# Performance work log

Hardware: AMD Instinct MI355X
Metric: run time of the kernel (lower is better)

The kernel has to match this reference:

```python
import math
import jax
import jax.numpy as jnp
from jax import lax
import numpy as np

D_MODEL = 2048
BATCH = 8
SEQ = 2048
DEPTH = 2
DEC_BATCH = 128
DEC_SEQ = 1
PAST_LEN = 8192

MIX_WIDTH = D_MODEL
N_MEM = 256
MEM_HEADS = 4
MEM_HD = 128
MEM_Q_DIM = MEM_HEADS * MEM_HD
WINDOW = 128
SWA_HD = 64
SWA_Q_HEADS = (MIX_WIDTH - MEM_Q_DIM) // SWA_HD
SWA_KV_HEADS = 4
SWA_GROUP = SWA_Q_HEADS // SWA_KV_HEADS
SWA_Q_DIM = SWA_Q_HEADS * SWA_HD
SWA_KV_DIM = SWA_KV_HEADS * SWA_HD
N_BUCKETS = 32
MAX_DISTANCE = WINDOW
HG_DK = 128
HG_DV = 128
HG_HEADS = (MIX_WIDTH - MEM_Q_DIM) // HG_DV
HG_K_DIM = HG_HEADS * HG_DK
HG_V_DIM = HG_HEADS * HG_DV
HG_CHUNK = 64
N_SWA_LAYERS = (DEPTH + 1) // 2
N_HG_LAYERS = DEPTH // 2
SWA_SPLITS = (SWA_Q_DIM, SWA_KV_DIM, SWA_KV_DIM, MEM_Q_DIM, MIX_WIDTH)
HG_SPLITS = (HG_K_DIM, HG_K_DIM, HG_V_DIM, MEM_Q_DIM, MIX_WIDTH)
DEEPNORM_ALPHA = (2.0 * DEPTH) ** 0.25
DEEPNORM_BETA = (8.0 * DEPTH) ** -0.25
LN_EPS = 1e-5
RMS_EPS = 1e-6


def _split(u, sizes):
    offs = [int(o) for o in np.cumsum(sizes)[:-1]]
    return jnp.split(u, offs, axis=-1)


def _layer_norm(x, w, b):
    xf = x.astype(jnp.float32)
    mu = jnp.mean(xf, axis=-1, keepdims=True)
    var = jnp.mean(jnp.square(xf - mu), axis=-1, keepdims=True)
    y = (xf - mu) * lax.rsqrt(var + LN_EPS) * w.astype(jnp.float32) + b.astype(jnp.float32)
    return y.astype(x.dtype)


def _t5_bucket(d):
    n = jnp.maximum(d, 0)
    max_exact = N_BUCKETS // 2
    nf = jnp.maximum(n, 1).astype(jnp.float32)
    large = max_exact + (jnp.log(nf / max_exact) / math.log(MAX_DISTANCE / max_exact)
                         * (N_BUCKETS - max_exact)).astype(jnp.int32)
    large = jnp.minimum(large, N_BUCKETS - 1)
    return jnp.where(n < max_exact, n, large)


def _banded_attend(qb, kb, vb, d, valid, sinks, rel_bias):
    n, nq, nk = d.shape
    bias = rel_bias.astype(jnp.float32)[_t5_bucket(d)]
    bias = jnp.transpose(bias, (0, 3, 1, 2)).reshape(n, SWA_KV_HEADS, SWA_GROUP, nq, nk)
    mask = valid & (d >= 0) & (d < WINDOW)
    s = jnp.einsum('bnqhgd,bnkhd->bnhgqk', qb, kb).astype(jnp.float32) * (SWA_HD ** -0.5) + bias[None]
    s = jnp.where(mask[None, :, None, None], s, -jnp.inf)
    sink = sinks.astype(jnp.float32).reshape(1, 1, SWA_KV_HEADS, SWA_GROUP, 1, 1)
    m = jnp.maximum(jnp.max(s, axis=-1, keepdims=True), sink)
    p = jnp.exp(s - m)
    p = p / (jnp.sum(p, axis=-1, keepdims=True) + jnp.exp(sink - m))
    return jnp.einsum('bnhgqk,bnkhd->bnqhgd', p.astype(vb.dtype), vb)


def _swa_prompt(q, k, v, sinks, rel_bias):
    b, t = q.shape[:2]
    nb = t // WINDOW
    qb = q.reshape(b, nb, WINDOW, SWA_KV_HEADS, SWA_GROUP, SWA_HD)
    kc = k.reshape(b, nb, WINDOW, SWA_KV_HEADS, SWA_HD)
    vc = v.reshape(b, nb, WINDOW, SWA_KV_HEADS, SWA_HD)

    def prev(a):
        return jnp.pad(a, ((0, 0), (1, 0), (0, 0), (0, 0), (0, 0)))[:, :-1]

    kb = jnp.concatenate([prev(kc), kc], axis=2)
    vb = jnp.concatenate([prev(vc), vc], axis=2)
    blk = jnp.arange(nb)[:, None, None] * WINDOW
    qpos = blk + jnp.arange(WINDOW)[None, :, None]
    kpos = blk - WINDOW + jnp.arange(2 * WINDOW)[None, None, :]
    o = _banded_attend(qb, kb, vb, qpos - kpos, kpos >= 0, sinks, rel_bias)
    keep = min(WINDOW, t)
    return o.reshape(b, t, SWA_Q_DIM), k[:, t - keep:], v[:, t - keep:]


def _swa_sample(q, k, v, buf_k, buf_v, sinks, rel_bias):
    b, t = q.shape[:2]
    nbuf = buf_k.shape[1]
    kk = jnp.concatenate([buf_k.astype(k.dtype), k], axis=1)
    vv = jnp.concatenate([buf_v.astype(v.dtype), v], axis=1)
    qpos = PAST_LEN + jnp.arange(t)
    kpos = PAST_LEN - nbuf + jnp.arange(nbuf + t)
    d = (qpos[:, None] - kpos[None, :])[None]
    valid = (kpos >= 0)[None, None, :]
    qb = q.reshape(b, 1, t, SWA_KV_HEADS, SWA_GROUP, SWA_HD)
    o = _banded_attend(qb, kk[:, None], vv[:, None], d, valid, sinks, rel_bias)
    return o.reshape(b, t, SWA_Q_DIM), kk[:, -nbuf:], vv[:, -nbuf:]


def _hgrn2_chunked(q, k, v, logf, s0):
    b, t, h, dk = q.shape
    dv = v.shape[-1]
    c = HG_CHUNK if t % HG_CHUNK == 0 else t
    n = t // c

    def blocks(a):
        return jnp.moveaxis(a.reshape(b, n, c, h, a.shape[-1]), 1, 0)

    causal = jnp.tril(jnp.ones((c, c), dtype=bool))[None, :, :, None, None]

    def step(state, xs):
        qc, kc, vc, gc = xs
        g_cum = jnp.cumsum(gc, axis=1)
        diff = g_cum[:, :, None] - g_cum[:, None, :]
        decay = jnp.exp(jnp.where(causal, diff, -jnp.inf))
        scores = jnp.einsum('bthk,btshk,bshk->bhts', qc, decay, kc)
        o = (jnp.einsum('bhts,bshv->bthv', scores, vc)
             + jnp.einsum('bthk,bhkv->bthv', qc * jnp.exp(g_cum), state))
        g_last = g_cum[:, -1]
        k_dec = kc * jnp.exp(g_last[:, None] - g_cum)
        state = jnp.exp(g_last)[..., None] * state + jnp.einsum('bshk,bshv->bhkv', k_dec, vc)
        return state, o

    s_fin, o = lax.scan(step, s0, (blocks(q), blocks(k), blocks(v), blocks(logf)))
    return jnp.moveaxis(o, 0, 1).reshape(b, t, h, dv), s_fin


def _swa_proj(h, w_in):
    b, t = h.shape[:2]
    q, k, v, mq, g = _split(jnp.einsum('btd,de->bte', h, w_in), SWA_SPLITS)
    return (q.reshape(b, t, SWA_Q_HEADS, SWA_HD), k.reshape(b, t, SWA_KV_HEADS, SWA_HD),
            v.reshape(b, t, SWA_KV_HEADS, SWA_HD), mq, g)


def _hgrn_branch(h, w_in, lb, norm_w, s0):
    b, t = h.shape[:2]
    q, f, iv, mq, g = _split(jnp.einsum('btd,de->bte', h, w_in), HG_SPLITS)
    fg = lb[None, None, :] + (1.0 - lb[None, None, :]) * jax.nn.sigmoid(f.astype(jnp.float32))
    qh = jax.nn.silu(q.astype(jnp.float32)).reshape(b, t, HG_HEADS, HG_DK)
    kh = (1.0 - fg).reshape(b, t, HG_HEADS, HG_DK)
    gh = jnp.log(fg).reshape(b, t, HG_HEADS, HG_DK)
    vh = iv.astype(jnp.float32).reshape(b, t, HG_HEADS, HG_DV)
    o, s_new = _hgrn2_chunked(qh, kh, vh, gh, s0.astype(jnp.float32))
    o = o * lax.rsqrt(jnp.mean(jnp.square(o), axis=-1, keepdims=True) + RMS_EPS) \
        * norm_w.astype(jnp.float32).reshape(HG_HEADS, HG_DV)
    return o.reshape(b, t, HG_V_DIM).astype(h.dtype), s_new, mq, g


def _mem_attend(mq, mk, mv):
    s = jnp.einsum('bthd,bmhd->bhtm', mq, mk).astype(jnp.float32) * (MEM_HD ** -0.5)
    p = jax.nn.softmax(s, axis=-1)
    return jnp.einsum('bhtm,bmhd->bthd', p.astype(mv.dtype), mv)


def _finish(h, mix, mq, g, mk, mv, w_out_i, ln_w_i, ln_b_i):
    b, t = h.shape[:2]
    mem_o = _mem_attend(mq.reshape(b, t, MEM_HEADS, MEM_HD), mk.astype(mq.dtype), mv.astype(mq.dtype))
    branch = jnp.concatenate([mix.astype(h.dtype), mem_o.reshape(b, t, MEM_Q_DIM).astype(h.dtype)], axis=-1) \
        * jax.nn.silu(g)
    y = jnp.einsum('bte,ed->btd', branch, w_out_i)
    return _layer_norm(DEEPNORM_ALPHA * h + y, ln_w_i, ln_b_i)


def setup_inputs(seed: int = 0) -> dict:
    key = jax.random.key(seed)
    ks = jax.random.split(key, 20)

    def nrm(k, shape, scale=1.0):
        return jax.random.normal(k, shape, jnp.float32) * scale

    win_buf = min(WINDOW, PAST_LEN)
    d_in = D_MODEL ** -0.5
    return {
        'x_prompt': nrm(ks[0], (BATCH, SEQ, D_MODEL)),
        'x_sample': nrm(ks[1], (DEC_BATCH, DEC_SEQ, D_MODEL)),
        'cache_mem_k': nrm(ks[2], (DEPTH, DEC_BATCH, N_MEM, MEM_HEADS, MEM_HD)),
        'cache_mem_v': nrm(ks[3], (DEPTH, DEC_BATCH, N_MEM, MEM_HEADS, MEM_HD)),
        'cache_swa_k': nrm(ks[4], (N_SWA_LAYERS, DEC_BATCH, win_buf, SWA_KV_HEADS, SWA_HD)),
        'cache_swa_v': nrm(ks[5], (N_SWA_LAYERS, DEC_BATCH, win_buf, SWA_KV_HEADS, SWA_HD)),
        'state_hgrn': nrm(ks[6], (N_HG_LAYERS, DEC_BATCH, HG_HEADS, HG_DK, HG_DV), 0.5),
        'mem_prompt': nrm(ks[7], (BATCH, N_MEM, D_MODEL)),
        'rel_bias': nrm(ks[8], (N_BUCKETS, SWA_Q_HEADS), 0.5),
        'swa_w_in': nrm(ks[9], (N_SWA_LAYERS, D_MODEL, sum(SWA_SPLITS)), d_in),
        'swa_sinks': nrm(ks[10], (N_SWA_LAYERS, SWA_Q_HEADS), 0.5),
        'hg_w_in': nrm(ks[11], (N_HG_LAYERS, D_MODEL, sum(HG_SPLITS)), d_in),
        'hg_lb_logits': nrm(ks[12], (DEPTH, HG_K_DIM)),
        'hg_norm_w': 1.0 + nrm(ks[13], (N_HG_LAYERS, HG_V_DIM), 0.02),
        'w_mem_k': nrm(ks[14], (DEPTH, D_MODEL, MEM_Q_DIM), d_in),
        'w_mem_v': nrm(ks[15], (DEPTH, D_MODEL, MEM_Q_DIM), d_in),
        'w_out': nrm(ks[16], (DEPTH, MIX_WIDTH, D_MODEL), DEEPNORM_BETA * MIX_WIDTH ** -0.5),
        'ln_w': 1.0 + nrm(ks[17], (DEPTH, D_MODEL), 0.02),
        'ln_b': nrm(ks[18], (DEPTH, D_MODEL), 0.02),
    }


def reference(x_prompt, x_sample, cache_mem_k, cache_mem_v, cache_swa_k, cache_swa_v, state_hgrn, mem_prompt,
              rel_bias, swa_w_in, swa_sinks, hg_w_in, hg_lb_logits, hg_norm_w, w_mem_k, w_mem_v, w_out, ln_w, ln_b):
    lb_all = jnp.cumsum(jax.nn.softmax(hg_lb_logits.astype(jnp.float32), axis=0), axis=0)
    lb_all = lb_all - lb_all[0:1]
    bp = x_prompt.shape[0]
    hp, hs = x_prompt, x_sample
    mk_list, mv_list = [], []
    swa_kp, swa_vp, swa_ks, swa_vs = [], [], [], []
    hg_sp, hg_ss = [], []
    for i in range(DEPTH):
        mk_p = jnp.einsum('bmd,de->bme', mem_prompt, w_mem_k[i]).reshape(bp, N_MEM, MEM_HEADS, MEM_HD)
        mv_p = jnp.einsum('bmd,de->bme', mem_prompt, w_mem_v[i]).reshape(bp, N_MEM, MEM_HEADS, MEM_HD)
        mk_list.append(mk_p)
        mv_list.append(mv_p)
        j = i // 2
        if i % 2 == 0:
            q, k, v, mq, g = _swa_proj(hp, swa_w_in[j])
            mix, kw, vw = _swa_prompt(q, k, v, swa_sinks[j], rel_bias)
            hp = _finish(hp, mix, mq, g, mk_p, mv_p, w_out[i], ln_w[i], ln_b[i])
            swa_kp.append(kw)
            swa_vp.append(vw)
            q, k, v, mq, g = _swa_proj(hs, swa_w_in[j])
            mix, kw, vw = _swa_sample(q, k, v, cache_swa_k[j], cache_swa_v[j], swa_sinks[j], rel_bias)
            hs = _finish(hs, mix, mq, g, cache_mem_k[i], cache_mem_v[i], w_out[i], ln_w[i], ln_b[i])
            swa_ks.append(kw.astype(cache_swa_k.dtype))
            swa_vs.append(vw.astype(cache_swa_v.dtype))
        else:
            s0 = jnp.zeros((bp, HG_HEADS, HG_DK, HG_DV), jnp.float32)
            mix, s_new, mq, g = _hgrn_branch(hp, hg_w_in[j], lb_all[i], hg_norm_w[j], s0)
            hp = _finish(hp, mix, mq, g, mk_p, mv_p, w_out[i], ln_w[i], ln_b[i])
            hg_sp.append(s_new.astype(x_prompt.dtype))
# ... rest of the reference not shown
```

## Files before the change

### kernel.hip

```cpp
#include <hip/hip_runtime.h>
#include <hip/hip_cooperative_groups.h>
#include <cstdio>
#include <cstdint>
namespace cg = cooperative_groups;
namespace pg8 {
#define PG8_LAS __attribute__((address_space(3)))
typedef unsigned short bf16_t;
typedef short bf16x8 __attribute__((ext_vector_type(8)));
typedef float f32x4 __attribute__((ext_vector_type(4)));
typedef unsigned u32x4 __attribute__((ext_vector_type(4)));
constexpr int BM = 256, BK = 64, HALF = 128, HTB = HALF * BK * 2  , STAGE_BYTES = 8 * HTB, NXCD = 8, WGM = 8;

__host__ __device__ __forceinline__ int lds_byte(int r, int c) { const int st = (r >> 4) * 2 + (c >> 5), rr = r & 15, cc = c & 31, ob = rr * 64 + cc * 2; return st * 1024 + (ob ^ (((ob >> 9) & 1) << 5)); }
__host__ __device__ __forceinline__ void stage_rc(int b, int& R, int& C) { const int st = b / 1024, sb = b % 1024, swz = sb ^ (((sb >> 9) & 1) << 5); R = (st >> 1) * 16 + swz / 64; C = (st & 1) * 32 + (swz % 64) / 2; }
__host__ __device__ __forceinline__ int perm32(int rho) { const int n = rho >> 4, i = rho & 15; return 8 * (i >> 2) + 4 * n + (i & 3); }

struct Unit { int pm, pn; };
struct Gemm { const bf16_t* A; const bf16_t* Bt; int M, N, K; };

struct StaticOrder {
    int nM, nN, nwg, G, c;
    __host__ __device__ void init(int M, int N, int G_, int c_) { nM = M / BM; nN = N / BM; nwg = nM * nN; G = G_; c = c_; }
    __host__ __device__ bool next(int i, Unit& u) const {
        const long L = (long)i * G + c; if (L >= nwg) return false;
// ... 555 lines not shown
      for (int g = 0; g < 6; ++g) *(LAS f32x4*)(red + (jq * 24 + vkvh * 6 + g) * 64 + d4 * 4) = oa[g]; }
    __syncthreads();
    for (int i = F.tid; i < 1536; i += 512) { const int head = i >> 6, d = i & 63; float o = 0.f;
#pragma unroll
        for (int q8 = 0; q8 < 8; ++q8) o += red[(q8 * 24 + head) * 64 + d];
        const float g = bf2f(U0[row * N0 + 2560 + i]);
        BR[row * DM + i] = f2bf(o * pinv[head] * silu_f(g)); }
}
__device__ __forceinline__ void mem_sample_unit(Frame& F, int layer, int b, int h, const bf16* U, int ldu, int mq_col0, int gate_col0) {
    bf16* BR = (bf16*)(F.ws + WS_BR);
    LAS float* sc = (LAS float*)(F.lds + 73728 + 32768);
    LAS float* red = sc + 256;
    const size_t row = (size_t)(ROW_S + b);
    const float* mk = F.in[2] + ((size_t)layer * NDEC + b) * (256 * 512) + h * 128; const float* mv = F.in[3] + ((size_t)layer * NDEC + b) * (256 * 512) + h * 128;
    const int half = F.lane >> 5, l32 = F.lane & 31, w = F.wave;
    const v2u qraw = *(const v2u*)(U + row * ldu + mq_col0 + h * 128 + l32 * 4);
    unsigned short graw = 0; if (F.tid < 128) graw = U[row * ldu + gate_col0 + 1536 + h * 128 + F.tid];
    f32x4 kv[16];
#pragma unroll
    for (int i = 0; i < 16; ++i) kv[i] = __builtin_nontemporal_load((const f32x4*)(mk + (size_t)(32 * w + 2 * i + half) * 512 + l32 * 4));
    __syncthreads();
    { const float sc0 = 0.08838834764831845f;
      const f32x4 qq = (f32x4){__uint_as_float(qraw.x << 16), __uint_as_float(qraw.x & 0xffff0000u), __uint_as_float(qraw.y << 16), __uint_as_float(qraw.y & 0xffff0000u)} * sc0;
#pragma unroll
      for (int i = 0; i < 16; ++i) { float p = kv[i].x * qq.x + kv[i].y * qq.y + kv[i].z * qq.z + kv[i].w * qq.w;
          p += __shfl_xor(p, 1); p += __shfl_xor(p, 2); p += __shfl_xor(p, 4); p += __shfl_xor(p, 8); p += __shfl_xor(p, 16);
          if (l32 == 0) sc[32 * w + 2 * i + half] = p; } }
    f32x4 vv[16];
#pragma unroll
    for (int i = 0; i < 16; ++i) vv[i] = __builtin_nontemporal_load((const f32x4*)(mv + (size_t)(32 * w + 2 * i + half) * 512 + l32 * 4));
    __syncthreads();
    if (w == 0) { float s[4]; float mx = -INFINITY;
#pragma unroll
        for (int i = 0; i < 4; ++i) { s[i] = sc[64 * i + F.lane]; mx = fmaxf(mx, s[i]); }
        mx = wave_max(mx); float sum = 0.f;
#pragma unroll
        for (int i = 0; i < 4; ++i) { s[i] = __expf(s[i] - mx); sum += s[i]; }
        sum = wave_sum(sum); const float inv = 1.f / sum;
#pragma unroll
        for (int i = 0; i < 4; ++i) sc[64 * i + F.lane] = s[i] * inv; }
    __syncthreads();
    { f32x4 o4 = {0.f, 0.f, 0.f, 0.f};
#pragma unroll
      for (int i = 0; i < 16; ++i) o4 += vv[i] * sc[32 * w + 2 * i + half];
      o4.x += __shfl_xor(o4.x, 32); o4.y += __shfl_xor(o4.y, 32); o4.z += __shfl_xor(o4.z, 32); o4.w += __shfl_xor(o4.w, 32);
      if (half == 0) *(LAS f32x4*)(red + w * 128 + l32 * 4) = o4; }
    __syncthreads();
    if (F.tid < 128) { float o = 0.f;
#pragma unroll
        for (int i = 0; i < 8; ++i) o += red[i * 128 + F.tid];
        BR[row * DM + 1536 + h * 128 + F.tid] = f2bf(o * silu_f(bf2f(graw))); }
}
__device__ __forceinline__ void hgrn_sample_unit(Frame& F, int b, int h) {
    const bf16* U1 = (const bf16*)(F.ws + WS_U1); bf16* BR = (bf16*)(F.ws + WS_BR);
    LAS float* qs = (LAS float*)(F.lds + 73728 + 49152);
    LAS float* fk = qs + 128; LAS float* kk = fk + 128; LAS float* vv = kk + 128; LAS float* red = vv + 128;
    LAS float* tot = red + 2048;
    const size_t row = (size_t)(ROW_S + b);
    const float* S0 = F.in[6] + ((size_t)b * 12 + h) * 16384; float* So = F.out + O_HSS + ((size_t)b * 12 + h) * 16384;
    const int c4 = F.tid & 31, kr = F.tid >> 5;
    f32x4 s4[8];
#pragma unroll
    for (int i = 0; i < 8; ++i) s4[i] = __builtin_nontemporal_load((const f32x4*)(S0 + (kr + 16 * i) * 128 + c4 * 4));
    unsigned short graw = 0, qraw = 0, fraw = 0, vraw = 0;
    if (F.tid < 128) { graw = U1[row * N1 + 5120 + h * 128 + F.tid]; qraw = U1[row * N1 + h * 128 + F.tid]; fraw = U1[row * N1 + 1536 + h * 128 + F.tid]; }
    else if (F.tid < 256) vraw = U1[row * N1 + 3072 + h * 128 + F.tid - 128];
    __syncthreads();
    if (F.tid < 128) { const int k = F.tid; const float l0 = F.in[12][h * 128 + k], l1 = F.in[12][1536 + h * 128 + k]; const float lb = fast_rcp(1.f + __expf(l0 - l1));
        const float fg = lb + (1.f - lb) * sigmoid_f(bf2f(fraw)); qs[k] = silu_f(bf2f(qraw)); fk[k] = fg; kk[k] = 1.f - fg; }
    else if (F.tid < 256) vv[F.tid - 128] = bf2f(vraw);
    __syncthreads();
    { const f32x4 v4 = *(const LAS f32x4*)(vv + c4 * 4); f32x4 o4 = {0.f, 0.f, 0.f, 0.f};
#pragma unroll
      for (int i = 0; i < 8; ++i) { const int k = kr + 16 * i; const f32x4 sn = s4[i] * fk[k] + v4 * kk[k];
          __builtin_nontemporal_store(sn, (f32x4*)(So + k * 128 + c4 * 4)); o4 += sn * qs[k]; }
      *(LAS f32x4*)(red + kr * 128 + c4 * 4) = o4; }
    __syncthreads();
    float o = 0.f;
    if (F.tid < 128) {
#pragma unroll
        for (int i = 0; i < 16; ++i) o += red[i * 128 + F.tid];
        const float ss = wave_sum(o * o); if (F.lane == 0) tot[F.wave] = ss; }
    __syncthreads();
    if (F.tid < 128) { const float rstd = 1.f / sqrtf((tot[0] + tot[1]) * (1.f / 128.f) + 1e-6f); const int c = h * 128 + F.tid;
        BR[row * DM + c] = f2bf(o * rstd * F.in[13][c] * silu_f(bf2f(graw))); }
}

constexpr int HG_REC = 41472, HGR_QG = 0, HGR_KDT = 16384, HGR_AS = 32768, HGR_EGL = 40960;
constexpr int HG_QG = 0, HG_QT = 17408, HG_KT = 34816, HG_VS = 52224, HG_KDT = 69632, HG_AS = 88064, HG_SEG = 97280, HG_EGL = 99328, HG_PART = 99840;
__device__ __forceinline__ float row16_sum(float v) {
    int x = __builtin_bit_cast(int, v);
    v += __builtin_bit_cast(float, __builtin_amdgcn_update_dpp(0, x, 0xB1, 0xF, 0xF, false)); x = __builtin_bit_cast(int, v);
    v += __builtin_bit_cast(float, __builtin_amdgcn_update_dpp(0, x, 0x4E, 0xF, 0xF, false)); x = __builtin_bit_cast(int, v);
    v += __builtin_bit_cast(float, __builtin_amdgcn_update_dpp(0, x, 0x141, 0xF, 0xF, false)); x = __builtin_bit_cast(int, v);
    v += __builtin_bit_cast(float, __builtin_amdgcn_update_dpp(0, x, 0x140, 0xF, 0xF, false));
    return v;
}
__device__ __forceinline__ void hgrn_prep_phase(Frame& F) {
    const bf16* U1 = (const bf16*)(F.ws + WS_U1); unsigned char* HG = F.ws + WS_HG;
    LAS unsigned char* L = F.lds; LAS float* SEG = (LAS float*)(L + HG_SEG);
    const int tid = F.tid, lane = F.lane, w = F.wave, fr = lane & 15, fq = lane >> 4;
    const int k = tid & 127, tq = tid >> 7;
    const float L2E = 1.4426950408889634f;
    unsigned short nqr[16], nfr[16];
#define HGP_LOAD(id_) do { const int bh_ = (id_) >> 5, c_ = (id_) & 31, b_ = bh_ / 12, h_ = bh_ % 12; const size_t r0_ = (size_t)b_ * SEQ + c_ * 64 + tq * 16; \
        _Pragma("unroll") for (int i = 0; i < 16; ++i) { nqr[i] = __builtin_nontemporal_load(U1 + (r0_ + i) * N1 + h_ * 128 + k); nfr[i] = __builtin_nontemporal_load(U1 + (r0_ + i) * N1 + 1536 + h_ * 128 + k); } } while (0)
    int id = F.bid;
    if (id < NB * 12 * 32) HGP_LOAD(id);
    __syncthreads();
#pragma unroll 1
    for (; id < NB * 12 * 32; id += F.G) {
        const int bh = id >> 5, h = bh % 12;
        unsigned char* rec = HG + (size_t)id * HG_REC;
        float lbk; { const float l0 = F.in[12][h * 128 + k], l1 = F.in[12][1536 + h * 128 + k]; lbk = fast_rcp(1.f + __expf(l0 - l1)); }
        const float oml = 1.f - lbk;
        float gl[16], qv[16], kv[16]; float run = 0.f;
#pragma unroll
        for (int i = 0; i < 16; ++i) { const float f = bf2f(nfr[i]), q = bf2f(nqr[i]);
            const float sg = fast_rcp(1.f + __builtin_amdgcn_exp2f(-L2E * f)); const float fg = __builtin_fmaf(sg, oml, lbk);
            run += __builtin_amdgcn_logf(fg); gl[i] = run; kv[i] = 1.f - fg; qv[i] = q * fast_rcp(1.f + __builtin_amdgcn_exp2f(-L2E * q)); }
        SEG[tq * 128 + k] = run;
        if (id + F.G < NB * 12 * 32) HGP_LOAD(id + F.G);
        LDS_BARRIER();
        const float s0 = SEG[k], s1 = SEG[128 + k], s2 = SEG[256 + k], s3 = SEG[384 + k];
        const float gmid = s0 + s1, glast = gmid + s2 + s3;
        const float basem = ((tq == 0) ? 0.f : (tq == 1) ? s0 : (tq == 2) ? gmid : gmid + s2) - gmid;
        const float egm = __builtin_amdgcn_exp2f(gmid), eglm = __builtin_amdgcn_exp2f(glast - gmid);
        if (tq == 0) *(float*)(rec + HGR_EGL + 4 * k) = __builtin_amdgcn_exp2f(glast);
        { unsigned kd[8];
#pragma unroll
          for (int i = 0; i < 16; ++i) { const int t = tq * 16 + i; const float x = __builtin_amdgcn_fmed3f(basem + gl[i], -115.f, 115.f);
              const float e1 = __builtin_amdgcn_exp2f(x), e2 = fast_rcp(e1); const float qt = qv[i] * e1, kt = kv[i] * e2;
              const unsigned pq = pk2(qt, qt * egm);
              *(LAS unsigned short*)(L + HG_QT + t * 272 + k * 2) = (unsigned short)(pq & 0xffffu);
              *(LAS unsigned short*)(L + HG_QG + t * 272 + k * 2) = (unsigned short)(pq >> 16);
              const unsigned pkk = pk2(kt, kt * eglm);
              *(LAS unsigned short*)(L + HG_KT + t * 272 + k * 2) = (unsigned short)(pkk & 0xffffu);
              if (i & 1) kd[i >> 1] |= (pkk & 0xffff0000u); else kd[i >> 1] = pkk >> 16; }
          *(LAS v4u*)(L + HG_KDT + k * 144 + tq * 32) = (v4u){kd[0], kd[1], kd[2], kd[3]};
          *(LAS v4u*)(L + HG_KDT + k * 144 + tq * 32 + 16) = (v4u){kd[4], kd[5], kd[6], kd[7]}; }
        LDS_BARRIER();
#pragma unroll
        for (int jj = 0; jj < 2; ++jj) { const int tile = 2 * w + jj, tt = tile >> 2, ts = tile & 3; f32x4 a = {0.f, 0.f, 0.f, 0.f};
            if (ts <= tt) {
#pragma unroll
                for (int ks = 0; ks < 4; ++ks) { const bf16x8 af = *(const LAS bf16x8*)(L + HG_QT + (16 * tt + fr) * 272 + (32 * ks + 8 * fq) * 2);
                    const bf16x8 bfv = *(const LAS bf16x8*)(L + HG_KT + (16 * ts + fr) * 272 + (32 * ks + 8 * fq) * 2);
                    a = __builtin_amdgcn_mfma_f32_16x16x32_bf16(af, bfv, a, 0, 0, 0); } }
#pragma unroll
            for (int r = 0; r < 4; ++r) { const int t = 16 * tt + 4 * fq + r, s = 16 * ts + fr; const float v = (ts <= tt && s <= t) ? a[r] : 0.f;
                *(LAS unsigned short*)(L + HG_AS + t * 144 + s * 2) = f2bf(v); } }
        LDS_BARRIER();
#pragma unroll
        for (int i = 0; i < 2; ++i) { const int p = tid + 512 * i; *(v4u*)(rec + HGR_QG + p * 16) = *(const LAS v4u*)(L + HG_QG + (p >> 4) * 272 + (p & 15) * 16); }
#pragma unroll
        for (int i = 0; i < 2; ++i) { const int p = tid + 512 * i; *(v4u*)(rec + HGR_KDT + p * 16) = *(const LAS v4u*)(L + HG_KDT + (p >> 3) * 144 + (p & 7) * 16); }
        { const int p = tid; *(v4u*)(rec + HGR_AS + p * 16) = *(const LAS v4u*)(L + HG_AS + (p >> 3) * 144 + (p & 7) * 16); }
        LDS_BARRIER();
    }
#undef HGP_LOAD
}
constexpr int HG_GT = 101888;
struct HgStage { v4u st[9]; f32x4 egl; };
__device__ __forceinline__ void hgs_load(HgStage& S, const unsigned char* HG, const bf16* U1, int b, int h, int cc, int tid) {
    typedef const __attribute__((address_space(1))) unsigned char* gp;
    gp rec = (gp)(HG + (size_t)cc * HG_REC); gp vb = (gp)(U1 + ((size_t)b * SEQ + cc * 64) * N1 + 3072 + h * 128);
    const unsigned o16 = (unsigned)tid * 16u, ov = ((unsigned)(tid >> 4) * N1 + (unsigned)(tid & 15) * 8u) * 2u;
    typedef const __attribute__((address_space(1))) v4u* g4; typedef const __attribute__((address_space(1))) f32x4* gf4;
    S.st[0] = __builtin_nontemporal_load((g4)(rec + HGR_QG + o16)); S.st[1] = __builtin_nontemporal_load((g4)(rec + HGR_QG + 8192 + o16));
    S.st[2] = __builtin_nontemporal_load((g4)(rec + HGR_KDT + o16)); S.st[3] = __builtin_nontemporal_load((g4)(rec + HGR_KDT + 8192 + o16));
    S.st[4] = __builtin_nontemporal_load((g4)(rec + HGR_AS + o16));
    S.st[5] = __builtin_nontemporal_load((g4)(vb + ov)); S.st[6] = __builtin_nontemporal_load((g4)(vb + (size_t)32 * N1 * 2 + ov));
    S.st[7] = __builtin_nontemporal_load((g4)(vb + 2048 * 2 + ov)); S.st[8] = __builtin_nontemporal_load((g4)(vb + (size_t)32 * N1 * 2 + 2048 * 2 + ov));
    if (tid < 32) S.egl = *(gf4)(rec + HGR_EGL + o16);
}
__device__ __forceinline__ void hgs_stage(const HgStage& S, LAS unsigned char* L, int tid) {
    const int r = tid >> 4, ch = tid & 15, r8 = tid >> 3, c8 = tid & 7;
    *(LAS v4u*)(L + HG_QG + r * 272 + ch * 16) = S.st[0]; *(LAS v4u*)(L + HG_QG + (32 + r) * 272 + ch * 16) = S.st[1];
    *(LAS v4u*)(L + HG_KDT + r8 * 144 + c8 * 16) = S.st[2]; *(LAS v4u*)(L + HG_KDT + (64 + r8) * 144 + c8 * 16) = S.st[3];
    *(LAS v4u*)(L + HG_AS + r8 * 144 + c8 * 16) = S.st[4];
    *(LAS v4u*)(L + HG_VS + r * 272 + ch * 16) = S.st[5]; *(LAS v4u*)(L + HG_VS + (32 + r) * 272 + ch * 16) = S.st[6];
    *(LAS v4u*)(L + HG_GT + r * 272 + ch * 16) = S.st[7]; *(LAS v4u*)(L + HG_GT + (32 + r) * 272 + ch * 16) = S.st[8];
    if (tid < 32) *(LAS f32x4*)(L + HG_EGL + tid * 16) = S.egl;
}
constexpr int HG_RSTD = 119296;
constexpr int HG_PART2 = 119552;
__device__ __forceinline__ void hgs_compute(f32x4 (&Sacc)[8], LAS unsigned char* L, v2u (&pend)[4], const f32x4 nw4, int tid, int w, int fr, int fq) {
    LAS float* EGL = (LAS float*)(L + HG_EGL); LAS float* PART = (LAS float*)(L + HG_PART2); LAS float* RSTD = (LAS float*)(L + HG_RSTD); const int dv0 = 16 * w;
#define SB() __builtin_amdgcn_sched_barrier(0)
    bf16x8 vf[2]; f32x4 o[4];
    { bf16x8 as[4][2];
#pragma unroll
      for (int ks = 0; ks < 2; ++ks) { const LAS unsigned char* vp = L + HG_VS + (32 * ks + 8 * fq + (fr >> 2)) * 272 + (dv0 + 4 * (fr & 3)) * 2;
          const s16x4 lo = vtr(vp), hi = vtr(vp + 4 * 272); vf[ks] = (bf16x8){lo[0], lo[1], lo[2], lo[3], hi[0], hi[1], hi[2], hi[3]}; }
#pragma unroll
      for (int tt = 0; tt < 4; ++tt)
#pragma unroll
          for (int ks = 0; ks < 2; ++ks) as[tt][ks] = *(const LAS bf16x8*)(L + HG_AS + (16 * tt + fr) * 144 + (32 * ks + 8 * fq) * 2);
      SB();
#pragma unroll
      for (int tt = 0; tt < 4; ++tt) { o[tt] = (f32x4){0.f, 0.f, 0.f, 0.f};
#pragma unroll
          for (int ks = 0; ks < 2; ++ks) o[tt] = __builtin_amdgcn_mfma_f32_16x16x32_bf16(vf[ks], as[tt][ks], o[tt], 0, 0, 0); }
      SB(); }
    bf16x8 sb[4];
#pragma unroll
    for (int mm = 0; mm < 4; ++mm) { v4u wv; wv.x = pk2(Sacc[2 * mm][0], Sacc[2 * mm][1]); wv.y = pk2(Sacc[2 * mm][2], Sacc[2 * mm][3]);
        wv.z = pk2(Sacc[2 * mm + 1][0], Sacc[2 * mm + 1][1]); wv.w = pk2(Sacc[2 * mm + 1][2], Sacc[2 * mm + 1][3]); sb[mm] = __builtin_bit_cast(bf16x8, wv); }
#pragma unroll
    for (int hh = 0; hh < 2; ++hh) { v2u qa[2][4][2];
#pragma unroll
        for (int t2 = 0; t2 < 2; ++t2)
#pragma unroll
            for (int mm = 0; mm < 4; ++mm) { const LAS unsigned char* qp = L + HG_QG + (16 * (2 * hh + t2) + fr) * 272 + (32 * mm + 4 * fq) * 2; qa[t2][mm][0] = *(const LAS v2u*)qp; qa[t2][mm][1] = *(const LAS v2u*)(qp + 32); }
        SB();
#pragma unroll
        for (int t2 = 0; t2 < 2; ++t2)
#pragma unroll
            for (int mm = 0; mm < 4; ++mm) o[2 * hh + t2] = __builtin_amdgcn_mfma_f32_16x16x32_bf16(sb[mm], __builtin_bit_cast(bf16x8, (v4u){qa[t2][mm][0].x, qa[t2][mm][0].y, qa[t2][mm][1].x, qa[t2][mm][1].y}), o[2 * hh + t2], 0, 0, 0);
        SB(); }
#pragma unroll
    for (int hh = 0; hh < 2; ++hh) { bf16x8 ka[4][2]; f32x4 ega[4];
#pragma unroll
        for (int T = 0; T < 4; ++T) { ega[T] = *(const LAS f32x4*)(EGL + 16 * (4 * hh + T) + 4 * fq);
#pragma unroll
            for (int ks = 0; ks < 2; ++ks) ka[T][ks] = *(const LAS bf16x8*)(L + HG_KDT + (16 * (4 * hh + T) + fr) * 144 + (32 * ks + 8 * fq) * 2); }
        SB();
#pragma unroll
        for (int T = 0; T < 4; ++T) { f32x4 acc = Sacc[4 * hh + T] * ega[T];
#pragma unroll
            for (int ks = 0; ks < 2; ++ks) acc = __builtin_amdgcn_mfma_f32_16x16x32_bf16(ka[T][ks], vf[ks], acc, 0, 0, 0);
            Sacc[4 * hh + T] = acc; }
        SB(); }
#undef SB
#pragma unroll
    for (int tt = 0; tt < 4; ++tt) { const f32x4 q = o[tt] * o[tt]; PART[(16 * tt + fr) * 32 + 4 * w + fq] = (q.x + q.y) + (q.z + q.w); }
    LDS_BARRIER();
    { const int t = tid >> 3, j = tid & 7; const f32x4 p = *(const LAS f32x4*)(PART + t * 32 + 4 * j); float s = (p.x + p.y) + (p.z + p.w);
      int x = __builtin_bit_cast(int, s);
      s += __builtin_bit_cast(float, __builtin_amdgcn_update_dpp(0, x, 0xB1, 0xF, 0xF, false)); x = __builtin_bit_cast(int, s);
      s += __builtin_bit_cast(float, __builtin_amdgcn_update_dpp(0, x, 0x4E, 0xF, 0xF, false)); x = __builtin_bit_cast(int, s);
      s += __builtin_bit_cast(float, __builtin_amdgcn_update_dpp(0, x, 0x141, 0xF, 0xF, false));
      if (j == 0) RSTD[t] = __builtin_amdgcn_rsqf(s * (1.f / 128.f) + 1e-6f); }
    LDS_BARRIER();
#pragma unroll
    for (int tt = 0; tt < 4; ++tt) { const int t = 16 * tt + fr; const float rstd = RSTD[t]; const v2u g2 = *(const LAS v2u*)(L + HG_GT + t * 272 + (dv0 + 4 * fq) * 2);
        const float g0 = __uint_as_float(g2.x << 16), g1 = __uint_as_float(g2.x & 0xffff0000u), g2f = __uint_as_float(g2.y << 16), g3 = __uint_as_float(g2.y & 0xffff0000u);
        const f32x4 y = o[tt] * rstd * nw4;
        pend[tt].x = pk2(y.x * silu_f(g0), y.y * silu_f(g1)); pend[tt].y = pk2(y.z * silu_f(g2f), y.w * silu_f(g3)); }
    LDS_BARRIER();
}
__device__ __forceinline__ void hgrn_seq_unit(Frame& F, int b, int h, int vflags) {
    const bf16* U1 = (const bf16*)(F.ws + WS_U1); bf16* BR = (bf16*)(F.ws + WS_BR); const unsigned char* HG = F.ws + WS_HG + (size_t)(b * 12 + h) * 32 * HG_REC;
    LAS unsigned char* L = F.lds;
    const int tid = F.tid, lane = F.lane, w = F.wave, fr = lane & 15, fq = lane >> 4;
    const f32x4 nw4 = *(const f32x4*)(F.in[13] + h * 128 + 16 * w + 4 * fq);
    f32x4 Sacc[8];
#pragma unroll
    for (int T = 0; T < 8; ++T) Sacc[T] = (f32x4){0.f, 0.f, 0.f, 0.f};
    HgStage SA, SB; SA.egl = SB.egl = (f32x4){0.f, 0.f, 0.f, 0.f};
    v2u pend[4];
#pragma unroll
    for (int i = 0; i < 4; ++i) pend[i] = (v2u){0u, 0u};
    hgs_load(SA, HG, U1, b, h, 0, tid); hgs_load(SB, HG, U1, b, h, 1, tid);
    __syncthreads();
#define HGS_STORE(cc) do { bf16* op_ = BR + ((size_t)b * SEQ + (cc) * 64 + fr) * DM + h * 128 + 16 * w + 4 * fq; \
        _Pragma("unroll") for (int tt = 0; tt < 4; ++tt) *(v2u*)(op_ + (size_t)(16 * tt) * DM) = pend[tt]; } while (0)
#define HGS_STEP(S, cc) do { if (!(vflags & 512)) hgs_stage(S, L, tid); asm volatile("" ::: "memory"); \
        if ((cc) > 0 && !(vflags & 128)) HGS_STORE((cc) - 1); asm volatile("" ::: "memory"); \
        if ((cc) + 2 < 32 && !(vflags & 64)) hgs_load(S, HG, U1, b, h, (cc) + 2, tid); \
        LDS_BARRIER(); if (!(vflags & 256)) hgs_compute(Sacc, L, pend, nw4, tid, w, fr, fq); } while (0)
#pragma unroll 1
    for (int c = 0; c < 32; c += 2) { HGS_STEP(SA, c); HGS_STEP(SB, c + 1); }
#undef HGS_STEP
    HGS_STORE(31);
#undef HGS_STORE
    float* So = F.out + O_HSP + ((size_t)b * 12 + h) * 16384;
#pragma unroll
    for (int T = 0; T < 8; ++T)
#pragma unroll
        for (int r = 0; r < 4; ++r) __builtin_nontemporal_store(Sacc[T][r], So + (16 * T + 4 * fq + r) * 128 + 16 * w + fr);
}

struct SkStoreProj { bf16* U; int ldu;
    __device__ __forceinline__ void operator()(int row, int col, f32x4 v) const { v2u o; o.x = pk2(v.x, v.y); o.y = pk2(v.z, v.w); *(v2u*)(U + (size_t)(ROW_S + row) * ldu + col) = o; } };
struct SkStoreOut { bf16* Z; int mode; const bf16* xb; const bf16* zprev; const float* stats; const float* lnw; const float* lnb;
    __device__ __forceinline__ void operator()(int row, int col, f32x4 v) const { const size_t ro = (size_t)(ROW_S + row) * DM + col; const v2u q = *(const v2u*)((mode == 0 ? xb : zprev) + ro);
        f32x4 r = (f32x4){__uint_as_float(q.x << 16), __uint_as_float(q.x & 0xffff0000u), __uint_as_float(q.y << 16), __uint_as_float(q.y & 0xffff0000u)};
        if (mode == 1) { const float mu = stats[2 * (ROW_S + row)], rs = stats[2 * (ROW_S + row) + 1]; r = (r - mu) * rs * *(const f32x4*)(lnw + col) + *(const f32x4*)(lnb + col); }
        const f32x4 y = r * ALPHA + v; v2u o; o.x = pk2(y.x, y.y); o.y = pk2(y.z, y.w); *(v2u*)(Z + ro) = o; } };
template <class Store>
__device__ __forceinline__ void skinny_unit(Frame& F, const bf16* A, const bf16* Bt, int n0, const Store& st) {
    const int lane = F.lane, fr = lane & 15, fq = lane >> 4, w = F.wave;
    f32x4 acc[8][2];
#pragma unroll
    for (int m = 0; m < 8; ++m) { acc[m][0] = (f32x4){0.f, 0.f, 0.f, 0.f}; acc[m][1] = (f32x4){0.f, 0.f, 0.f, 0.f}; }
    const bf16* ap = A + (size_t)fr * DM + 256 * w + 8 * fq; const bf16* bp = Bt + (size_t)(n0 + fr) * DM + 256 * w + 8 * fq;
#pragma unroll 4
    for (int ks = 0; ks < 8; ++ks) { bf16x8 bfr[2], afr[8];
#pragma unroll
        for (int n = 0; n < 2; ++n) bfr[n] = *(const bf16x8*)(bp + (size_t)n * 16 * DM + ks * 32);
#pragma unroll
        for (int m = 0; m < 8; ++m) afr[m] = *(const bf16x8*)(ap + (size_t)m * 16 * DM + ks * 32);
#pragma unroll
        for (int m = 0; m < 8; ++m)
#pragma unroll
            for (int n = 0; n < 2; ++n) acc[m][n] = __builtin_amdgcn_mfma_f32_16x16x32_bf16(bfr[n], afr[m], acc[m][n], 0, 0, 0); }
    LAS f32x4* red = (LAS f32x4*)F.lds;
    __syncthreads();
#pragma unroll
    for (int m = 0; m < 8; ++m)
#pragma unroll
        for (int n = 0; n < 2; ++n) red[(w * 16 + m * 2 + n) * 64 + lane] = acc[m][n];
    __syncthreads();
#pragma unroll
    for (int n = 0; n < 2; ++n) { f32x4 s = {0.f, 0.f, 0.f, 0.f};
#pragma unroll
        for (int ww = 0; ww < 8; ++ww) s += red[(ww * 16 + w * 2 + n) * 64 + lane];
        st(16 * w + fr, n0 + 16 * n + 4 * fq, s); }
}
template <class Store>
__device__ __forceinline__ void skinny_phase(Frame& F, const bf16* A, const bf16* Bt, int N, int span, const Store& st) {
    if (span > F.G) span = F.G;
    const int first = F.G - 1 - F.bid; if (first >= span) return;
    for (int u = first; u < N / 32; u += span) skinny_unit(F, A, Bt, 32 * u, st);
}

#define XB_TMO      128
#define XB_XCNT(j)  (256  + 64 * (j))
#define XB_XSUB(j)  (1280 + 64 * (j))
#define XB_XGEN(j)  (2304 + 64 * (j))
#define XB_TOP      3328
#define XB_TOPGEN   3392
#define XCD_BAR_WORDS 3456
#define XB_SPIN_CAP (1u << 18)

__device__ __forceinline__ unsigned xb_ld(unsigned* p)              { return __hip_atomic_load(p, __ATOMIC_RELAXED, __HIP_MEMORY_SCOPE_AGENT); }
__device__ __forceinline__ unsigned xb_add(unsigned* p, unsigned v) { return __hip_atomic_fetch_add(p, v, __ATOMIC_RELAXED, __HIP_MEMORY_SCOPE_AGENT); }
__device__ __forceinline__ unsigned xb_xcc_id() { return (unsigned)__builtin_amdgcn_s_getreg((3 << 11) | 20) & 0xFu; }
#define XB_SPIN(cond, bar) do { unsigned _sp = 0; while (cond) { __builtin_amdgcn_s_sleep(1); \
    if ((++_sp & 255u) == 0u) { if (xb_ld(&(bar)[XB_TMO])) break; if (_sp > XB_SPIN_CAP) { atomicAdd(&(bar)[XB_TMO], 1u); break; } } } } while (0)

struct XcdBarrier {
    unsigned* bar; unsigned x;
    volatile LAS unsigned* st;
};

__device__ __forceinline__ XcdBarrier xcd_barrier_post(unsigned* bar, volatile LAS unsigned* st) {
    XcdBarrier b; b.bar = bar; b.x = xb_xcc_id(); b.st = st;
    if (threadIdx.x == 0) (void)xb_add(&bar[XB_XCNT(b.x)], 1u);
    return b;
}
__device__ __forceinline__ void xcd_barrier_complete(unsigned* bar, unsigned x, unsigned& nloc, unsigned& nx) {
    const unsigned G = gridDim.x * gridDim.y * gridDim.z;
    unsigned sum, cnt, mine, sp = 0u;
    for (;;) {
        sum = 0u; cnt = 0u; mine = 0u;
#pragma unroll
        for (unsigned j = 0; j < 16; ++j) { const unsigned c = xb_ld(&bar[XB_XCNT(j)]); sum += c; cnt += (c > 0u) ? 1u : 0u; mine = (j == x) ? c : mine; }
        if (sum == G) break;
        __builtin_amdgcn_s_sleep(1);
        if ((++sp & 255u) == 0u) { if (xb_ld(&bar[XB_TMO])) break; if (sp > XB_SPIN_CAP) { atomicAdd(&bar[XB_TMO], 1u); break; } }
    }
    nloc = mine > 0u ? mine : 1u; nx = cnt > 0u ? cnt : 1u;
}

__device__ __forceinline__ void xcd_barrier(const XcdBarrier& b) {
    asm volatile("s_waitcnt vmcnt(0)" ::: "memory");
    __syncthreads();
    if (threadIdx.x == 0) {
        unsigned* bar = b.bar;
        __builtin_amdgcn_s_waitcnt(0);
        unsigned nloc = b.st[0], nx = b.st[1];
        if (nloc == 0u) { xcd_barrier_complete(bar, b.x, nloc, nx); b.st[0] = nloc; b.st[1] = nx; }
        const unsigned old = xb_add(&bar[XB_XSUB(b.x)], 1u);
        const unsigned gen = old / nloc;
        if (old + 1u == (gen + 1u) * nloc) {
            __builtin_amdgcn_fence(__ATOMIC_RELEASE, "agent");
            asm volatile("s_waitcnt vmcnt(0)" ::: "memory");
            const unsigned og = xb_add(&bar[XB_TOP], 1u);
            const unsigned tg = og / nx;
            if (og + 1u == (tg + 1u) * nx) xb_add(&bar[XB_TOPGEN], 1u);
            else XB_SPIN(xb_ld(&bar[XB_TOPGEN]) == tg, bar);
            __builtin_amdgcn_fence(__ATOMIC_ACQUIRE, "agent");
            xb_add(&bar[XB_XGEN(b.x)], 1u);
            asm volatile("s_waitcnt vmcnt(0)" ::: "memory");
        } else {
            XB_SPIN(xb_ld(&bar[XB_XGEN(b.x)]) == gen, bar);
            __builtin_amdgcn_fence(__ATOMIC_ACQUIRE, "agent");
            asm volatile("s_waitcnt vmcnt(0)" ::: "memory");
        }
    }
    __syncthreads();
}

constexpr int LDS_MISC = LDS_BYTES - 256;
constexpr size_t CTL_ZERO_BYTES = 262144;
struct Args { const float* in[19]; float* out; unsigned char* ws; int ph_lo, ph_hi, li, flags; };
constexpr int N_PHASES = 10;
#ifndef MK_PLAN
#define MK_PLAN 0
#endif

__global__ void __launch_bounds__(512, 2) fwd_megakernel(Args args) {
    extern __shared__ __attribute__((aligned(16))) unsigned char lds_raw[];
    Frame F;
    F.lds = (LAS unsigned char*)lds_raw;
    F.tid = threadIdx.x; F.lane = F.tid & 63; F.wave = __builtin_amdgcn_readfirstlane(F.tid >> 6);
    F.G = gridDim.x; F.bid = blockIdx.x;
#pragma unroll
    for (int i = 0; i < 19; ++i) F.in[i] = args.in[i];
    F.out = args.out; F.ws = args.ws;
    const int lo = args.ph_lo, hi = args.ph_hi, fl = args.flags;
    if (F.tid < 64) ((LAS unsigned*)(F.lds + LDS_MISC))[F.tid] = 0u;
    __syncthreads();
    XcdBarrier bar = xcd_barrier_post((unsigned*)(F.ws + WS_CTL) + 1024 + args.li * 4096, (volatile LAS unsigned*)(F.lds + LDS_MISC));
#define IN(k) (lo <= (k) && (k) < hi)
#define SEAM(k) do { if (IN(k) && IN((k) + 1)) { xcd_barrier(bar); } } while (0)
    const int gw = F.bid * 8 + F.wave, NGW = F.G * 8;
    bf16* A0 = (bf16*)(F.ws + WS_A0); bf16* U0 = (bf16*)(F.ws + WS_U0); bf16* U1 = (bf16*)(F.ws + WS_U1); bf16* BR = (bf16*)(F.ws + WS_BR);
    bf16* H1 = (bf16*)(F.ws + WS_H1); bf16* Z0 = (bf16*)(F.ws + WS_Z0); bf16* Z1 = (bf16*)(F.ws + WS_Z1); float* STATS = (float*)(F.ws + WS_MISC);
    bf16* WT0 = (bf16*)(F.ws + WS_WT0); bf16* WT1 = (bf16*)(F.ws + WS_WT1); bf16* WO = (bf16*)(F.ws + WS_WO); bf16* MKVB = (bf16*)(F.ws + WS_MKVB);

    if (IN(0)) { p0_prologue(F); }
    SEAM(0);
    if (IN(1)) {
        pg8::Gemm g{A0, WT0, A0_ROWS, N0 + 2048, DM};
        pg8::OrderExt S; S.init(NTOK, N0, F.G, F.bid, 64, ROWS_ACT / 256, N0 / 256, 8);
        pg8::EpiProj E{U0, N0, N0 / 256, ROWS_ACT / 256, F.out + O_MK, MKVB};
// ... 150 lines not shown
```

Measured before the change: 1.555 ms.

## Stream HGRN chunk operands into double-buffered LDS via global_load_lds with XOR swizzle

The sequential HGRN recurrence loop now double-buffers its per-chunk operands (QG, KDT, AS, V) in LDS, loading them with direct global-to-LDS DMA instead of staging through registers. The producer now writes its records in an XOR-swizzled order so the compute side can read them without padding, using precomputed LDS addresses. This is meant to cut register pressure and the VGPR-to-LDS copy cost and to overlap the next chunk's loads with the current compute. The trade-offs are a full vmcnt wait each iteration, a larger LDS footprint for two buffers, and a swizzle that has to match exactly between writer and reader.

After: 1.552 ms (median of 2 runs). Within noise of the previous version (-0.2%).

```diff
diff --git a/kernel.hip b/kernel.hip
--- a/kernel.hip
+++ b/kernel.hip
@@ -731,51 +731,45 @@
                 *(LAS unsigned short*)(L + HG_AS + t * 144 + s * 2) = f2bf(v); } }
         LDS_BARRIER();
 #pragma unroll
-        for (int i = 0; i < 2; ++i) { const int p = tid + 512 * i; *(v4u*)(rec + HGR_QG + p * 16) = *(const LAS v4u*)(L + HG_QG + (p >> 4) * 272 + (p & 15) * 16); }
-#pragma unroll
-        for (int i = 0; i < 2; ++i) { const int p = tid + 512 * i; *(v4u*)(rec + HGR_KDT + p * 16) = *(const LAS v4u*)(L + HG_KDT + (p >> 3) * 144 + (p & 7) * 16); }
-        { const int p = tid; *(v4u*)(rec + HGR_AS + p * 16) = *(const LAS v4u*)(L + HG_AS + (p >> 3) * 144 + (p & 7) * 16); }
+        for (int i = 0; i < 2; ++i) { const int p = tid + 512 * i, r = p >> 4; *(v4u*)(rec + HGR_QG + p * 16) = *(const LAS v4u*)(L + HG_QG + r * 272 + ((p & 15) ^ (r & 15)) * 16); }
+#pragma unroll
+        for (int i = 0; i < 2; ++i) { const int p = tid + 512 * i, r = p >> 3; *(v4u*)(rec + HGR_KDT + p * 16) = *(const LAS v4u*)(L + HG_KDT + r * 144 + ((p & 7) ^ (r & 7)) * 16); }
+        { const int p = tid, r = p >> 3; *(v4u*)(rec + HGR_AS + p * 16) = *(const LAS v4u*)(L + HG_AS + r * 144 + ((p & 7) ^ (r & 7)) * 16); }
         LDS_BARRIER();
     }
 #undef HGP_LOAD
 }
-constexpr int HG_GT = 101888;
-struct HgStage { v4u st[9]; f32x4 egl; };
-__device__ __forceinline__ void hgs_load(HgStage& S, const unsigned char* HG, const bf16* U1, int b, int h, int cc, int tid) {
-    typedef const __attribute__((address_space(1))) unsigned char* gp;
-    gp rec = (gp)(HG + (size_t)cc * HG_REC); gp vb = (gp)(U1 + ((size_t)b * SEQ + cc * 64) * N1 + 3072 + h * 128);
-    const unsigned o16 = (unsigned)tid * 16u, ov = ((unsigned)(tid >> 4) * N1 + (unsigned)(tid & 15) * 8u) * 2u;
+constexpr int SQ_BUF = 57344, SQ_QG = 0, SQ_KDT = 16384, SQ_AS = 32768, SQ_V = 40960;
+constexpr int SQ_GT = 114688, SQ_EGL = 132096, SQ_RSTD = 132608, SQ_PART = 132864;
+struct HgStage { v4u g[2]; f32x4 egl; };
+__device__ __forceinline__ void hgs_dma(LAS unsigned char* Lb, const unsigned char* rec, const bf16* U1row0, int h, int w, int lane) {
+    typedef const __attribute__((address_space(1))) unsigned* gu;
+#pragma unroll
+    for (int i = 0; i < 2; ++i) { const int q = 2 * w + i;
+        __builtin_amdgcn_global_load_lds((gu)(rec + HGR_QG + q * 1024 + lane * 16), (LAS unsigned*)(Lb + SQ_QG + q * 1024), 16, 0, 0);
+        __builtin_amdgcn_global_load_lds((gu)(rec + HGR_KDT + q * 1024 + lane * 16), (LAS unsigned*)(Lb + SQ_KDT + q * 1024), 16, 0, 0);
+        const int r = 4 * q + (lane >> 4), c = (lane & 15) ^ (r & 15);
+        __builtin_amdgcn_global_load_lds((gu)(U1row0 + (size_t)r * N1 + 3072 + h * 128 + c * 8), (LAS unsigned*)(Lb + SQ_V + q * 1024), 16, 0, 0); }
+    __builtin_amdgcn_global_load_lds((gu)(rec + HGR_AS + w * 1024 + lane * 16), (LAS unsigned*)(Lb + SQ_AS + w * 1024), 16, 0, 0);
+}
+__device__ __forceinline__ void hgs_load(HgStage& S, const unsigned char* rec, const bf16* U1row0, int h, int tid) {
     typedef const __attribute__((address_space(1))) v4u* g4; typedef const __attribute__((address_space(1))) f32x4* gf4;
-    S.st[0] = __builtin_nontemporal_load((g4)(rec + HGR_QG + o16)); S.st[1] = __builtin_nontemporal_load((g4)(rec + HGR_QG + 8192 + o16));
-    S.st[2] = __builtin_nontemporal_load((g4)(rec + HGR_KDT + o16)); S.st[3] = __builtin_nontemporal_load((g4)(rec + HGR_KDT + 8192 + o16));
-    S.st[4] = __builtin_nontemporal_load((g4)(rec + HGR_AS + o16));
-    S.st[5] = __builtin_nontemporal_load((g4)(vb + ov)); S.st[6] = __builtin_nontemporal_load((g4)(vb + (size_t)32 * N1 * 2 + ov));
-    S.st[7] = __builtin_nontemporal_load((g4)(vb + 2048 * 2 + ov)); S.st[8] = __builtin_nontemporal_load((g4)(vb + (size_t)32 * N1 * 2 + 2048 * 2 + ov));
-    if (tid < 32) S.egl = *(gf4)(rec + HGR_EGL + o16);
-}
-__device__ __forceinline__ void hgs_stage(const HgStage& S, LAS unsigned char* L, int tid) {
-    const int r = tid >> 4, ch = tid & 15, r8 = tid >> 3, c8 = tid & 7;
-    *(LAS v4u*)(L + HG_QG + r * 272 + ch * 16) = S.st[0]; *(LAS v4u*)(L + HG_QG + (32 + r) * 272 + ch * 16) = S.st[1];
-    *(LAS v4u*)(L + HG_KDT + r8 * 144 + c8 * 16) = S.st[2]; *(LAS v4u*)(L + HG_KDT + (64 + r8) * 144 + c8 * 16) = S.st[3];
-    *(LAS v4u*)(L + HG_AS + r8 * 144 + c8 * 16) = S.st[4];
-    *(LAS v4u*)(L + HG_VS + r * 272 + ch * 16) = S.st[5]; *(LAS v4u*)(L + HG_VS + (32 + r) * 272 + ch * 16) = S.st[6];
-    *(LAS v4u*)(L + HG_GT + r * 272 + ch * 16) = S.st[7]; *(LAS v4u*)(L + HG_GT + (32 + r) * 272 + ch * 16) = S.st[8];
-    if (tid < 32) *(LAS f32x4*)(L + HG_EGL + tid * 16) = S.egl;
-}
-constexpr int HG_RSTD = 119296;
-constexpr int HG_PART2 = 119552;
-__device__ __forceinline__ void hgs_compute(f32x4 (&Sacc)[8], LAS unsigned char* L, v2u (&pend)[4], const f32x4 nw4, int tid, int w, int fr, int fq) {
-    LAS float* EGL = (LAS float*)(L + HG_EGL); LAS float* PART = (LAS float*)(L + HG_PART2); LAS float* RSTD = (LAS float*)(L + HG_RSTD); const int dv0 = 16 * w;
+    const bf16* gp = U1row0 + (size_t)(tid >> 4) * N1 + 5120 + h * 128 + (tid & 15) * 8;
+    S.g[0] = __builtin_nontemporal_load((g4)gp); S.g[1] = __builtin_nontemporal_load((g4)(gp + (size_t)32 * N1));
+    if (tid < 32) S.egl = *(gf4)(rec + HGR_EGL + tid * 16);
+}
+struct SqAddr { unsigned qg[4][2], as[2], kd[2], vt[2][2]; };
+__device__ __forceinline__ void hgs_compute(f32x4 (&Sacc)[8], LAS unsigned char* L, LAS unsigned char* Lb, const SqAddr& A, v2u (&pend)[4], const f32x4 nw4, int tid, int w, int fr, int fq) {
+    LAS float* EGL = (LAS float*)(L + SQ_EGL); LAS float* PART = (LAS float*)(L + SQ_PART); LAS float* RSTD = (LAS float*)(L + SQ_RSTD); const int dv0 = 16 * w;
 #define SB() __builtin_amdgcn_sched_barrier(0)
     bf16x8 vf[2]; f32x4 o[4];
     { bf16x8 as[4][2];
 #pragma unroll
-      for (int ks = 0; ks < 2; ++ks) { const LAS unsigned char* vp = L + HG_VS + (32 * ks + 8 * fq + (fr >> 2)) * 272 + (dv0 + 4 * (fr & 3)) * 2;
-          const s16x4 lo = vtr(vp), hi = vtr(vp + 4 * 272); vf[ks] = (bf16x8){lo[0], lo[1], lo[2], lo[3], hi[0], hi[1], hi[2], hi[3]}; }
+      for (int ks = 0; ks < 2; ++ks) { const s16x4 lo = vtr(Lb + A.vt[ks][0]), hi = vtr(Lb + A.vt[ks][1]); vf[ks] = (bf16x8){lo[0], lo[1], lo[2], lo[3], hi[0], hi[1], hi[2], hi[3]}; }
 #pragma unroll
       for (int tt = 0; tt < 4; ++tt)
 #pragma unroll
-          for (int ks = 0; ks < 2; ++ks) as[tt][ks] = *(const LAS bf16x8*)(L + HG_AS + (16 * tt + fr) * 144 + (32 * ks + 8 * fq) * 2);
+          for (int ks = 0; ks < 2; ++ks) as[tt][ks] = *(const LAS bf16x8*)(Lb + A.as[ks] + tt * 2048);
       SB();
 #pragma unroll
       for (int tt = 0; tt < 4; ++tt) { o[tt] = (f32x4){0.f, 0.f, 0.f, 0.f};
@@ -791,7 +785,7 @@
 #pragma unroll
         for (int t2 = 0; t2 < 2; ++t2)
 #pragma unroll
-            for (int mm = 0; mm < 4; ++mm) { const LAS unsigned char* qp = L + HG_QG + (16 * (2 * hh + t2) + fr) * 272 + (32 * mm + 4 * fq) * 2; qa[t2][mm][0] = *(const LAS v2u*)qp; qa[t2][mm][1] = *(const LAS v2u*)(qp + 32); }
+            for (int mm = 0; mm < 4; ++mm) { qa[t2][mm][0] = *(const LAS v2u*)(Lb + A.qg[mm][0] + (2 * hh + t2) * 4096); qa[t2][mm][1] = *(const LAS v2u*)(Lb + A.qg[mm][1] + (2 * hh + t2) * 4096); }
         SB();
 #pragma unroll
         for (int t2 = 0; t2 < 2; ++t2)
@@ -803,7 +797,7 @@
 #pragma unroll
         for (int T = 0; T < 4; ++T) { ega[T] = *(const LAS f32x4*)(EGL + 16 * (4 * hh + T) + 4 * fq);
 #pragma unroll
-            for (int ks = 0; ks < 2; ++ks) ka[T][ks] = *(const LAS bf16x8*)(L + HG_KDT + (16 * (4 * hh + T) + fr) * 144 + (32 * ks + 8 * fq) * 2); }
+            for (int ks = 0; ks < 2; ++ks) ka[T][ks] = *(const LAS bf16x8*)(Lb + A.kd[ks] + (4 * hh + T) * 2048); }
         SB();
 #pragma unroll
         for (int T = 0; T < 4; ++T) { f32x4 acc = Sacc[4 * hh + T] * ega[T];
@@ -823,37 +817,52 @@
       if (j == 0) RSTD[t] = __builtin_amdgcn_rsqf(s * (1.f / 128.f) + 1e-6f); }
     LDS_BARRIER();
 #pragma unroll
-    for (int tt = 0; tt < 4; ++tt) { const int t = 16 * tt + fr; const float rstd = RSTD[t]; const v2u g2 = *(const LAS v2u*)(L + HG_GT + t * 272 + (dv0 + 4 * fq) * 2);
+    for (int tt = 0; tt < 4; ++tt) { const int t = 16 * tt + fr; const float rstd = RSTD[t]; const v2u g2 = *(const LAS v2u*)(L + SQ_GT + t * 272 + (dv0 + 4 * fq) * 2);
         const float g0 = __uint_as_float(g2.x << 16), g1 = __uint_as_float(g2.x & 0xffff0000u), g2f = __uint_as_float(g2.y << 16), g3 = __uint_as_float(g2.y & 0xffff0000u);
         const f32x4 y = o[tt] * rstd * nw4;
         pend[tt].x = pk2(y.x * silu_f(g0), y.y * silu_f(g1)); pend[tt].y = pk2(y.z * silu_f(g2f), y.w * silu_f(g3)); }
-    LDS_BARRIER();
 }
 __device__ __forceinline__ void hgrn_seq_unit(Frame& F, int b, int h, int vflags) {
     const bf16* U1 = (const bf16*)(F.ws + WS_U1); bf16* BR = (bf16*)(F.ws + WS_BR); const unsigned char* HG = F.ws + WS_HG + (size_t)(b * 12 + h) * 32 * HG_REC;
     LAS unsigned char* L = F.lds;
     const int tid = F.tid, lane = F.lane, w = F.wave, fr = lane & 15, fq = lane >> 4;
     const f32x4 nw4 = *(const f32x4*)(F.in[13] + h * 128 + 16 * w + 4 * fq);
+    SqAddr A;
+#pragma unroll
+    for (int mm = 0; mm < 4; ++mm)
+#pragma unroll
+        for (int hf = 0; hf < 2; ++hf) A.qg[mm][hf] = SQ_QG + fr * 256 + (((4 * mm + (fq >> 1) + 2 * hf) ^ fr) << 4) + 8 * (fq & 1);
+#pragma unroll
+    for (int ks = 0; ks < 2; ++ks) { A.as[ks] = SQ_AS + fr * 128 + (((4 * ks + fq) ^ (fr & 7)) << 4); A.kd[ks] = SQ_KDT + fr * 128 + (((4 * ks + fq) ^ (fr & 7)) << 4);
+#pragma unroll
+        for (int hf = 0; hf < 2; ++hf) { const int R = 32 * ks + 8 * fq + (fr >> 2) + 4 * hf; A.vt[ks][hf] = SQ_V + R * 256 + (((2 * w + ((fr & 3) >> 1)) ^ (R & 15)) << 4) + 8 * (fr & 1); } }
     f32x4 Sacc[8];
 #pragma unroll
     for (int T = 0; T < 8; ++T) Sacc[T] = (f32x4){0.f, 0.f, 0.f, 0.f};
-    HgStage SA, SB; SA.egl = SB.egl = (f32x4){0.f, 0.f, 0.f, 0.f};
+    HgStage S; S.egl = (f32x4){0.f, 0.f, 0.f, 0.f};
     v2u pend[4];
 #pragma unroll
     for (int i = 0; i < 4; ++i) pend[i] = (v2u){0u, 0u};
-    hgs_load(SA, HG, U1, b, h, 0, tid); hgs_load(SB, HG, U1, b, h, 1, tid);
-    __syncthreads();
-#define HGS_STORE(cc) do { bf16* op_ = BR + ((size_t)b * SEQ + (cc) * 64 + fr) * DM + h * 128 + 16 * w + 4 * fq; \
-        _Pragma("unroll") for (int tt = 0; tt < 4; ++tt) *(v2u*)(op_ + (size_t)(16 * tt) * DM) = pend[tt]; } while (0)
-#define HGS_STEP(S, cc) do { if (!(vflags & 512)) hgs_stage(S, L, tid); asm volatile("" ::: "memory"); \
-        if ((cc) > 0 && !(vflags & 128)) HGS_STORE((cc) - 1); asm volatile("" ::: "memory"); \
-        if ((cc) + 2 < 32 && !(vflags & 64)) hgs_load(S, HG, U1, b, h, (cc) + 2, tid); \
-        LDS_BARRIER(); if (!(vflags & 256)) hgs_compute(Sacc, L, pend, nw4, tid, w, fr, fq); } while (0)
+    __syncthreads();
+    hgs_dma(L, HG, U1 + (size_t)b * SEQ * N1, h, w, lane); hgs_load(S, HG, U1 + (size_t)b * SEQ * N1, h, tid);
 #pragma unroll 1
-    for (int c = 0; c < 32; c += 2) { HGS_STEP(SA, c); HGS_STEP(SB, c + 1); }
-#undef HGS_STEP
-    HGS_STORE(31);
-#undef HGS_STORE
+    for (int c = 0; c < 32; ++c) {
+        LAS unsigned char* Lb = L + (c & 1) * SQ_BUF;
+        asm volatile("s_waitcnt vmcnt(0)" ::: "memory");
+        LDS_BARRIER();
+        { const int r = tid >> 4, ch = tid & 15; *(LAS v4u*)(L + SQ_GT + r * 272 + ch * 16) = S.g[0]; *(LAS v4u*)(L + SQ_GT + (32 + r) * 272 + ch * 16) = S.g[1];
+          if (tid < 32) *(LAS f32x4*)(L + SQ_EGL + tid * 16) = S.egl; }
+        if (c > 0) { bf16* op = BR + ((size_t)b * SEQ + (c - 1) * 64 + fr) * DM + h * 128 + 16 * w + 4 * fq;
+#pragma unroll
+            for (int tt = 0; tt < 4; ++tt) *(v2u*)(op + (size_t)(16 * tt) * DM) = pend[tt]; }
+        if (c + 1 < 32) { const bf16* u1n = U1 + ((size_t)b * SEQ + (c + 1) * 64) * N1; const unsigned char* recn = HG + (size_t)(c + 1) * HG_REC;
+            hgs_dma(L + ((c + 1) & 1) * SQ_BUF, recn, u1n, h, w, lane); hgs_load(S, recn, u1n, h, tid); }
+        LDS_BARRIER();
+        hgs_compute(Sacc, L, Lb, A, pend, nw4, tid, w, fr, fq);
+    }
+    { bf16* op = BR + ((size_t)b * SEQ + 31 * 64 + fr) * DM + h * 128 + 16 * w + 4 * fq;
+#pragma unroll
+      for (int tt = 0; tt < 4; ++tt) *(v2u*)(op + (size_t)(16 * tt) * DM) = pend[tt]; }
     float* So = F.out + O_HSP + ((size_t)b * 12 + h) * 16384;
 #pragma unroll
     for (int T = 0; T < 8; ++T)
```
